# Kernel optimization log

Hardware: AMD Instinct MI355X
Metric: run time of the kernel (lower is better)

The kernel has to match this reference:

```python
"""Hybrid streaming-encoder block: parallel head groups (forgetting attention + differential attention)
sharing one combined input projection and one output projection, then a memory cross-attention
sub-layer, then a squared-ReLU MLP, all pre-RMSNorm with plain residual adds, then a final RMSNorm.

Inputs:  x   (BATCH, SEQ, D_MODEL) float32 residual stream
         mem (BATCH, N_MEM, D_MODEL) float32 fixed memory tokens
         per-layer parameters stacked on a leading DEPTH axis; one shared T5 relative bias table.
Output:  (BATCH, SEQ, D_MODEL)
"""
import math
import jax, jax.numpy as jnp
from jax import lax

D_MODEL = 4096
BATCH = 4
SEQ = 4096
DEPTH = 1

CHUNK = 64
Q_BLOCK = 128
HEAD_DIM = 128
MIX_WIDTH = D_MODEL
H_FOX = (MIX_WIDTH // 2) // HEAD_DIM
H_DIFF = (MIX_WIDTH // 2) // (2 * HEAD_DIM)
N_BUCKETS = 32
MAX_DISTANCE = 128
N_MEM = 256
H_MEM = 4
MEM_HEAD_DIM = D_MODEL // H_MEM
D_FF = 4 * D_MODEL
NORM_EPS = 1e-6
SUBLN_EPS = 1e-5
NEG_INF = -1e30

W_FOX_Q = H_FOX * HEAD_DIM
W_FOX_K = H_FOX * HEAD_DIM
W_FOX_V = H_FOX * HEAD_DIM
W_FOX_F = H_FOX
W_DIFF_Q = H_DIFF * 2 * HEAD_DIM
W_DIFF_K = H_DIFF * 2 * HEAD_DIM
W_DIFF_V = H_DIFF * 2 * HEAD_DIM
IN_WIDTH = W_FOX_Q + W_FOX_K + W_FOX_V + W_FOX_F + W_DIFF_Q + W_DIFF_K + W_DIFF_V


def rms_norm(x, g, eps=NORM_EPS):
    xf = x.astype(jnp.float32)
    y = xf * lax.rsqrt(jnp.mean(xf * xf, axis=-1, keepdims=True) + eps)
    return (y * g.astype(jnp.float32)).astype(x.dtype)


def split_offsets():
    widths = [W_FOX_Q, W_FOX_K, W_FOX_V, W_FOX_F, W_DIFF_Q, W_DIFF_K, W_DIFF_V]
    offs, acc = [], 0
    for w in widths[:-1]:
        acc += w
        offs.append(acc)
    return offs


def t5_bucket(rel):
    """Bidirectional T5 bucket of rel = key_pos - query_pos (int32) -> [0, N_BUCKETS)."""
    half = N_BUCKETS // 2
    max_exact = half // 2
    ret = jnp.where(rel > 0, half, 0)
    n = jnp.abs(rel)
    nf = jnp.maximum(n, 1).astype(jnp.float32)
    large = max_exact + (jnp.log(nf / max_exact) / math.log(MAX_DISTANCE / max_exact)
                         * (half - max_exact)).astype(jnp.int32)
    large = jnp.minimum(large, half - 1)
    return ret + jnp.where(n < max_exact, n, large)


def forgetting_attention(q, k, v, log_f):
    """FoX: softmax(q k^T / sqrt(d) + c[t] - c[s]) v, c = cumsum(log f); per-frame causal s <= t.
    q, k, v: (B, S, H, Dh); log_f: (B, S, H) float32."""
    B, S, H, Dh = q.shape
    nb = S // Q_BLOCK
    cum = jnp.cumsum(log_f, axis=1).transpose(0, 2, 1)
    cum_b = cum.reshape(B, H, nb, Q_BLOCK).transpose(2, 0, 1, 3)
    q_b = q.reshape(B, nb, Q_BLOCK, H, Dh).transpose(1, 0, 2, 3, 4)
    kf = k.astype(jnp.float32)
    kpos = jnp.arange(S)
    scale = Dh ** -0.5

    def block(args):
        i, qi, ci = args
        qpos = i * Q_BLOCK + jnp.arange(Q_BLOCK)
        logits = jnp.einsum('bqhd,bkhd->bhqk', qi.astype(jnp.float32), kf) * scale
        logits = logits + (ci[..., :, None] - cum[:, :, None, :])
        mask = kpos[None, :] <= qpos[:, None]
        logits = jnp.where(mask, logits, NEG_INF)
        p = jax.nn.softmax(logits, axis=-1).astype(v.dtype)
        return jnp.einsum('bhqk,bkhd->bqhd', p, v)

    out = lax.map(block, (jnp.arange(nb), q_b, cum_b))
    return out.transpose(1, 0, 2, 3, 4).reshape(B, S, H, Dh)


def differential_attention(q, k, v, lam, rel_bias, g_subln, lambda_init):
    """Diff attention: (softmax(q1 k1^T/sqrt(d) + b) - lam * softmax(q2 k2^T/sqrt(d) + b)) v,
    b = shared T5 relative bias, chunk-causal mask; then per-head RMSNorm * (1 - lambda_init).
    q, k: (B, S, H, 2, Dh); v: (B, S, H, 2*Dh)."""
    B, S, H, _, Dh = q.shape
    nb = S // Q_BLOCK
    q_b = q.reshape(B, nb, Q_BLOCK, H, 2, Dh).transpose(1, 0, 2, 3, 4, 5)
    kf = k.astype(jnp.float32)
    kpos = jnp.arange(S)
    scale = Dh ** -0.5

    def block(args):
        i, qi = args
        qpos = i * Q_BLOCK + jnp.arange(Q_BLOCK)
        bias = rel_bias[t5_bucket(kpos[None, :] - qpos[:, None])]
        bias = bias.transpose(2, 0, 1).astype(jnp.float32)
        logits = jnp.einsum('bqhcd,bkhcd->bchqk', qi.astype(jnp.float32), kf) * scale + bias
        mask = (kpos // CHUNK)[None, :] <= (qpos // CHUNK)[:, None]
        logits = jnp.where(mask, logits, NEG_INF)
        p = jax.nn.softmax(logits, axis=-1)
        a = p[:, 0] - lam * p[:, 1]
        return jnp.einsum('bhqk,bkhe->bqhe', a.astype(v.dtype), v)

    out = lax.map(block, (jnp.arange(nb), q_b))
    out = out.transpose(1, 0, 2, 3, 4).reshape(B, S, H, 2 * Dh)
    out = rms_norm(out, g_subln, eps=SUBLN_EPS)
    return out * (1.0 - lambda_init)


def memory_cross_attention(c, m, wq, wk, wv, wo):
    """c: (B, S, D) normalised stream; m: (B, M, D) normalised memory."""
    B, S, _ = c.shape
    M = m.shape[1]
    q = (c @ wq).reshape(B, S, H_MEM, MEM_HEAD_DIM)
    k = (m @ wk).reshape(B, M, H_MEM, MEM_HEAD_DIM)
    v = (m @ wv).reshape(B, M, H_MEM, MEM_HEAD_DIM)
    logits = jnp.einsum('bqhd,bmhd->bhqm', q.astype(jnp.float32), k.astype(jnp.float32)) * MEM_HEAD_DIM ** -0.5
    p = jax.nn.softmax(logits, axis=-1).astype(v.dtype)
    o = jnp.einsum('bhqm,bmhd->bqhd', p, v).reshape(B, S, H_MEM * MEM_HEAD_DIM)
    return o @ wo


def setup_inputs(seed: int = 0) -> dict:
    key = jax.random.key(seed)
    ks = jax.random.split(key, 24)
    D, L = D_MODEL, DEPTH

    def nrm(k, shape, scale):
        return jax.random.normal(k, shape, jnp.float32) * scale

    def gain(k, shape):
        return 1.0 + 0.02 * jax.random.normal(k, shape, jnp.float32)

    return {
        "x": nrm(ks[0], (BATCH, SEQ, D), 1.0),
        "mem": nrm(ks[1], (BATCH, N_MEM, D), 1.0),
        "g_mix": gain(ks[2], (L, D)),
        "w_in": nrm(ks[3], (L, D, IN_WIDTH), D ** -0.5),
        "b_forget": 2.0 + 0.1 * jax.random.normal(ks[4], (L, H_FOX), jnp.float32),
        "lambda_q1": nrm(ks[5], (L, HEAD_DIM), 0.1),
        "lambda_k1": nrm(ks[6], (L, HEAD_DIM), 0.1),
        "lambda_q2": nrm(ks[7], (L, HEAD_DIM), 0.1),
        "lambda_k2": nrm(ks[8], (L, HEAD_DIM), 0.1),
        "g_subln": gain(ks[9], (L, 2 * HEAD_DIM)),
        "rel_bias": nrm(ks[10], (N_BUCKETS, H_DIFF), 0.5),
        "w_out": nrm(ks[11], (L, MIX_WIDTH, D), MIX_WIDTH ** -0.5),
        "g_cross": gain(ks[12], (L, D)),
        "g_mem": gain(ks[13], (L, D)),
        "wq_mem": nrm(ks[14], (L, D, H_MEM * MEM_HEAD_DIM), D ** -0.5),
        "wk_mem": nrm(ks[15], (L, D, H_MEM * MEM_HEAD_DIM), D ** -0.5),
        "wv_mem": nrm(ks[16], (L, D, H_MEM * MEM_HEAD_DIM), D ** -0.5),
        "wo_mem": nrm(ks[17], (L, H_MEM * MEM_HEAD_DIM, D), (H_MEM * MEM_HEAD_DIM) ** -0.5),
        "g_mlp": gain(ks[18], (L, D)),
        "w_up": nrm(ks[19], (L, D, D_FF), D ** -0.5),
        "w_down": nrm(ks[20], (L, D_FF, D), D_FF ** -0.5),
        "g_final": gain(ks[21], (D,)),
    }


def reference(x, mem, g_mix, w_in, b_forget, lambda_q1, lambda_k1, lambda_q2, lambda_k2,
              g_subln, rel_bias, w_out, g_cross, g_mem, wq_mem, wk_mem, wv_mem, wo_mem,
              g_mlp, w_up, w_down, g_final):
    B, S, _ = x.shape
    offs = split_offsets()
    h = x
    for l in range(DEPTH):
        a = rms_norm(h, g_mix[l])
        proj = a @ w_in[l]
        q_f, k_f, v_f, f_logit, q_d, k_d, v_d = jnp.split(proj, offs, axis=-1)

        log_f = jax.nn.log_sigmoid((f_logit + b_forget[l]).astype(jnp.float32))
        fox = forgetting_attention(q_f.reshape(B, S, H_FOX, HEAD_DIM),
                                   k_f.reshape(B, S, H_FOX, HEAD_DIM),
                                   v_f.reshape(B, S, H_FOX, HEAD_DIM), log_f)

        lambda_init = 0.8 - 0.6 * math.exp(-0.3 * l)
        lam = (jnp.exp(jnp.sum(lambda_q1[l].astype(jnp.float32) * lambda_k1[l].astype(jnp.float32)))
               - jnp.exp(jnp.sum(lambda_q2[l].astype(jnp.float32) * lambda_k2[l].astype(jnp.float32)))
               + lambda_init)
        diff = differential_attention(q_d.reshape(B, S, H_DIFF, 2, HEAD_DIM),
                                      k_d.reshape(B, S, H_DIFF, 2, HEAD_DIM),
                                      v_d.reshape(B, S, H_DIFF, 2 * HEAD_DIM),
                                      lam, rel_bias, g_subln[l], lambda_init)

        mixed = jnp.concatenate([fox.reshape(B, S, W_FOX_V), diff.reshape(B, S, W_DIFF_V)], axis=-1)
        h = h + mixed @ w_out[l]

        h = h + memory_cross_attention(rms_norm(h, g_cross[l]), rms_norm(mem, g_mem[l]),
                                       wq_mem[l], wk_mem[l], wv_mem[l], wo_mem[l])

        u = rms_norm(h, g_mlp[l]) @ w_up[l]
        h = h + jnp.square(jax.nn.relu(u)) @ w_down[l]
    return rms_norm(h, g_final)
```

## Files before the change

### kernel.hip

```cpp
#include <hip/hip_runtime.h>
#include <cstdio>
#include <cstdint>

#ifndef PROBE_DUP_MASK
#define PROBE_DUP_MASK 0
#endif
#ifndef MK_PER_PHASE
#define MK_PER_PHASE 0
#endif

namespace pg8 {
#define PG8_LAS __attribute__((address_space(3)))
typedef unsigned short bf16_t;
typedef short bf16x8 __attribute__((ext_vector_type(8)));
typedef float f32x4 __attribute__((ext_vector_type(4)));
typedef float f32x2 __attribute__((ext_vector_type(2)));
typedef unsigned u32x4 __attribute__((ext_vector_type(4)));
typedef unsigned u32x2 __attribute__((ext_vector_type(2)));
constexpr int BM = 256, BK = 64, HALF = 128, HTB = HALF * BK * 2, STAGE_BYTES = 8 * HTB, NXCD = 8, WGM = 8;

__host__ __device__ __forceinline__ int lds_byte(int r, int c) { const int st = (r >> 4) * 2 + (c >> 5), rr = r & 15, cc = c & 31, ob = rr * 64 + cc * 2; return st * 1024 + (ob ^ (((ob >> 9) & 1) << 5)); }
__host__ __device__ __forceinline__ void stage_rc(int b, int& R, int& C) { const int st = b / 1024, sb = b % 1024, swz = sb ^ (((sb >> 9) & 1) << 5); R = (st >> 1) * 16 + swz / 64; C = (st & 1) * 32 + (swz % 64) / 2; }
__host__ __device__ __forceinline__ int perm32(int rho) { const int n = rho >> 4, i = rho & 15; return 8 * (i >> 2) + 4 * n + (i & 3); }

struct Unit { int pm, pn; };

struct StaticOrder {
    int nM, nN, nwg, G, c;
    __host__ __device__ __forceinline__ void init(int M, int N, int G_, int c_) { nM = M / BM; nN = N / BM; nwg = nM * nN; G = G_; c = c_; }
    __host__ __device__ __forceinline__ bool next(int i, Unit& u) const {
        const long L = (long)i * G + c; if (L >= nwg) return false;
        int wgid = (int)L; { const int q = nwg / NXCD, r = nwg % NXCD, xcd = wgid % NXCD, off = wgid / NXCD; wgid = (xcd < r ? xcd * (q + 1) : r * (q + 1) + (xcd - r) * q) + off; }
        const int nig = WGM * nN, gid = wgid / nig, fm = gid * WGM, gsz = (nM - fm) < WGM ? (nM - fm) : WGM;
        u.pm = fm + ((wgid % nig) % gsz); u.pn = (wgid % nig) / gsz; return true;
    }
};

__device__ __forceinline__ unsigned cvt_pk_bf16(float lo, float hi) { unsigned r; asm volatile("v_cvt_pk_bf16_f32 %0, %1, %2" : "=v"(r) : "v"(lo), "v"(hi)); return r; }
__device__ __forceinline__ int hw_lane() { unsigned l; asm volatile("v_mbcnt_lo_u32_b32 %0, -1, 0\n\tv_mbcnt_hi_u32_b32 %0, -1, %0" : "=v"(l)); return (int)(l & 63u); }

template <bool ABLK, bool BBLK> struct MapPlainT {
    const char* A; const char* Bt; int lda, ldb, K;
    __device__ __forceinline__ unsigned blk(int R, int C) const { return (unsigned)(((R >> 4) * (K / 32) + (C >> 5)) * 1024 + ((R & 15) * 32 + (C & 31)) * 2); }
    __device__ __forceinline__ unsigned voffA(int R, int C) const { return ABLK ? blk(R, C) : (unsigned)(R * lda + C) * 2u; }
    __device__ __forceinline__ size_t kstepA() const { return ABLK ? (size_t)2048 : (size_t)(BK * 2); }
    __device__ __forceinline__ size_t hstepA() const { return ABLK ? (size_t)8 * (K / 32) * 1024 : (size_t)HALF * lda * 2; }
    __device__ __forceinline__ unsigned voffB(int R, int C) const { return BBLK ? blk(R, C) : (unsigned)(R * ldb + C) * 2u; }
    __device__ __forceinline__ size_t kstepB() const { return BBLK ? (size_t)2048 : (size_t)(BK * 2); }
    __device__ __forceinline__ size_t hstepB() const { return BBLK ? (size_t)8 * (K / 32) * 1024 : (size_t)HALF * ldb * 2; }
    __device__ __forceinline__ const char* a_base(const Unit& u) const { return A + (ABLK ? (size_t)u.pm * 16 * (K / 32) * 1024 : (size_t)u.pm * 256 * lda * 2); }
    __device__ __forceinline__ const char* b_base(const Unit& u) const { return Bt + (BBLK ? (size_t)u.pn * 16 * (K / 32) * 1024 : (size_t)u.pn * 256 * ldb * 2); }
};
typedef MapPlainT<false, false> MapPlain;
typedef MapPlainT<false, true> MapPlainB;
typedef MapPlainT<true, true> MapPlainAB;
struct MapBlkA {
// ... 592 lines not shown
        _Pragma("unroll") for (int j_ = 0; j_ < 4; ++j_) DMA16(g_ + j_ * 4096 + voff, vdst0 + (VB_) * SHM_V + j_ * 4096);                 \
        _Pragma("unroll") for (int j_ = 0; j_ < 4; ++j_) DMA16(g_ + (VHALF_B + j_ * 4096) + voff, vdst1 + (VB_) * SHM_V + j_ * 4096); } while (0)
__device__ __forceinline__ float dpp_xor1(float v) { return __int_as_float(__builtin_amdgcn_mov_dpp(__float_as_int(v), 0xB1, 0xF, 0xF, true)); }
__device__ __forceinline__ float half_sum32(float v) {
    v += __int_as_float(__builtin_amdgcn_mov_dpp(__float_as_int(v), 0xB1, 0xF, 0xF, true));
    v += __int_as_float(__builtin_amdgcn_mov_dpp(__float_as_int(v), 0x4E, 0xF, 0xF, true));
    v += __int_as_float(__builtin_amdgcn_mov_dpp(__float_as_int(v), 0x141, 0xF, 0xF, true));
    v += __int_as_float(__builtin_amdgcn_mov_dpp(__float_as_int(v), 0x140, 0xF, 0xF, true));
    { auto rr = __builtin_amdgcn_permlane16_swap(__float_as_uint(v), __float_as_uint(v), false, false); v = __uint_as_float(rr[0]) + __uint_as_float(rr[1]); }
    return v;
}
__device__ __forceinline__ void dattn_prime(const BlockRef& cur, char* lds, PG8_LAS unsigned char* ldsL, DSeam& S, const int wid_) {
    const int wid = wid_ & 7, lane = pg8::hw_lane(), tid = wid * 64 + lane, r32 = lane & 31, hi = lane >> 5;
    D_LANE_OFFS(); (void)voff; (void)vdst0; (void)vdst1;
    char* qsl = lds + D_OFF_Q + wid * ((8 - DQR) * 1024) + lane * 16;
#pragma unroll
    for (int d0 = 0; d0 < DQR; ++d0) S.qr[d0] = ld8(cur.Q + (size_t)(wid * QBLK + r32) * D + d0 * 16 + hi * 8);
#pragma unroll
    for (int d0 = DQR; d0 < 8; ++d0) { const bf16x8 t = ld8(cur.Q + (size_t)(wid * QBLK + r32) * D + d0 * 16 + hi * 8); *(bf16x8*)(qsl + (d0 - DQR) * 1024) = t; }
    if (grp == 0) DMA_K(cur.K, cur.kb0, 0);
    S.tb = 0; if (tid < 64) *(f32x4*)((float*)(lds + OFF_TAB) + tid * 4) = *(const f32x4*)(cur.tab + tid * 4);
    VMW(); __syncthreads();
    if (grp == 1) __syncthreads();
}
constexpr int D_OFF_CV = D_LDS_BYTES;
constexpr int CV_N = 4096, CV_KBLK = 512;
struct CvState { const float* src; bf16* dst; int next, end, hist; };
#define CV_DMA(h, par) do { const int it_ = (h) >> 1, kh_ = (h) & 1, nbk_ = CV_N >> 6, kb_ = it_ / nbk_, nb_ = it_ - kb_ * nbk_, wv_ = wid & 3;                   \
        const char* g_ = (const char*)(cv.src + (size_t)(64 * kb_ + 32 * kh_ + 8 * wv_) * CV_N + 64 * nb_);                                             \
        const unsigned off_ = (unsigned)(((lane >> 4) * CV_N + 4 * ((lane & 15) ^ (4 * wv_))) * 4);       \
        PG8_LAS unsigned char* l_ = ldsL + D_OFF_CV + (par) * 8192 + wv_ * 2048;                                                                         \
        __builtin_amdgcn_global_load_lds((const unsigned*)(g_ + off_), (PG8_LAS unsigned*)l_, 16, 0, 0);                                                 \
        __builtin_amdgcn_global_load_lds((const unsigned*)(g_ + (size_t)CV_N * 16 + off_), (PG8_LAS unsigned*)(l_ + 1024), 16, 0, 0); } while (0)
#define CV_CONVERT(h, par) do { const int it_ = (h) >> 1, kh_ = (h) & 1, nbk_ = CV_N >> 6, kb_ = it_ / nbk_, nb_ = it_ - kb_ * nbk_, wv_ = wid & 3;               \
        const int nl_ = lane >> 2, kg_ = lane & 3, ch_ = ((16 * wv_ + nl_) >> 2) ^ (4 * kg_);                                                            \
        const float* s_ = (const float*)(lds + D_OFF_CV + (par) * 8192 + kg_ * 2048 + ch_ * 16 + (nl_ & 3) * 4);         \
        float v_[8]; _Pragma("unroll") for (int j_ = 0; j_ < 8; ++j_) v_[j_] = s_[j_ * 64];                                                              \
        u32x4 o_; o_[0] = cvtpk(v_[0], v_[1]); o_[1] = cvtpk(v_[2], v_[3]); o_[2] = cvtpk(v_[4], v_[5]); o_[3] = cvtpk(v_[6], v_[7]);                     \
        *(u32x4*)(cv.dst + ((size_t)(4 * nb_ + wv_) * CV_KBLK + 2 * kb_ + kh_) * 512 + lane * 8) = o_; } while (0)
__device__ __forceinline__ void cv_finish(CvState& cv, char* lds, PG8_LAS unsigned char* ldsL, const int wid_) {
    const int wid = wid_ & 7, lane = pg8::hw_lane(), grp = wid >> 2;
    if (cv.hist & 1) { const int h_ = cv.next - 1; if (grp == 1) VMW(); __syncthreads(); if (grp == 1) CV_CONVERT(h_, h_ & 1); __syncthreads(); cv.hist = 0; }
    while (cv.next < cv.end) { const int h_ = cv.next++; if (grp == 1) { CV_DMA(h_, 0); VMW(); } __syncthreads(); if (grp == 1) CV_CONVERT(h_, 0); __syncthreads(); }
}
__device__ __forceinline__ void dattn_finish(const int wid_) { if (((wid_ & 7) >> 2) == 0) __syncthreads(); }
#define KRD(dst, a, off) asm volatile("ds_read_b128 %0, %1 offset:%2" : "=v"(dst) : "v"(a), "i"(off) : "memory")
#define TRD(dst, a, off) asm volatile("ds_read_b64_tr_b16 %0, %1 offset:%2" : "=v"(dst) : "v"(a), "i"(off) : "memory")
#define LGKW1(n, x) asm volatile("s_waitcnt lgkmcnt(%1)" : "+v"(x) : "i"(n) : "memory")
#define LGKW2(n, x, y) asm volatile("s_waitcnt lgkmcnt(%2)" : "+v"(x), "+v"(y) : "i"(n) : "memory")
#define MFMA(a, b, c) __builtin_amdgcn_mfma_f32_32x32x16_bf16(a, b, c, 0, 0, 0)
#define VCAT(l, h) ((bf16x8){l[0], l[1], l[2], l[3], h[0], h[1], h[2], h[3]})
#define ZERO16 ((f32x16){0.f, 0.f, 0.f, 0.f, 0.f, 0.f, 0.f, 0.f, 0.f, 0.f, 0.f, 0.f, 0.f, 0.f, 0.f, 0.f})
#define DM_QKPV(KB_, VB_) do { \
        KRD(ks0, ka0, (KB_) * SHM_K + 0); \
        KRD(ks1, ka0, (KB_) * SHM_K + 8192); \
        KRD(ks2, ka1, (KB_) * SHM_K + 0); \
        KRD(ks3, ka1, (KB_) * SHM_K + 8192); \
        KRD(ks4, ka2, (KB_) * SHM_K + 0); \
        KRD(ks5, ka2, (KB_) * SHM_K + 8192); \
        KRD(qs0, qa, 0); \
        KRD(qs1, qa, 1024); \
        LGKW1(7, ks0); pX0 = MFMA(ks0, S.qr[0], ZERO16); SBAR(); \
        KRD(ks0, ka3, (KB_) * SHM_K + 0); \
        LGKW1(7, ks1); pX1 = MFMA(ks1, S.qr[0], ZERO16); SBAR(); \
        KRD(ks1, ka3, (KB_) * SHM_K + 8192); \
        LGKW1(7, ks2); pX0 = MFMA(ks2, S.qr[1], pX0); SBAR(); \
// ... 166 lines not shown
        TRD(vl5, vb1, (VB_) * SHM_V + 12800); TRD(vh5, vb1, (VB_) * SHM_V + 14848); \
        LGKW2(10, vl0, vh0); o[4] = MFMA(pa2, VCAT(vl0, vh0), o[4]); SBAR(); \
        TRD(vl0, vb1, (VB_) * SHM_V + 1024); TRD(vh0, vb1, (VB_) * SHM_V + 3072); \
        LGKW2(10, vl1, vh1); o[4] = MFMA(pa3, VCAT(vl1, vh1), o[4]); SBAR(); \
        TRD(vl1, vb1, (VB_) * SHM_V + 5120); TRD(vh1, vb1, (VB_) * SHM_V + 7168); \
        LGKW2(10, vl2, vh2); o[5] = MFMA(pa0, VCAT(vl2, vh2), o[5]); SBAR(); \
        TRD(vl2, vb1, (VB_) * SHM_V + 9216); TRD(vh2, vb1, (VB_) * SHM_V + 11264); \
        LGKW2(10, vl3, vh3); o[5] = MFMA(pa1, VCAT(vl3, vh3), o[5]); SBAR(); \
        TRD(vl3, vb1, (VB_) * SHM_V + 13312); TRD(vh3, vb1, (VB_) * SHM_V + 15360); \
        LGKW2(10, vl4, vh4); o[5] = MFMA(pa2, VCAT(vl4, vh4), o[5]); SBAR(); \
        TRD(vl4, vb1, (VB_) * SHM_V + 1536); TRD(vh4, vb1, (VB_) * SHM_V + 3584); \
        LGKW2(10, vl5, vh5); o[5] = MFMA(pa3, VCAT(vl5, vh5), o[5]); SBAR(); \
        TRD(vl5, vb1, (VB_) * SHM_V + 5632); TRD(vh5, vb1, (VB_) * SHM_V + 7680); \
        LGKW2(10, vl0, vh0); o[6] = MFMA(pa0, VCAT(vl0, vh0), o[6]); SBAR(); \
        TRD(vl0, vb1, (VB_) * SHM_V + 9728); TRD(vh0, vb1, (VB_) * SHM_V + 11776); \
        LGKW2(10, vl1, vh1); o[6] = MFMA(pa1, VCAT(vl1, vh1), o[6]); SBAR(); \
        TRD(vl1, vb1, (VB_) * SHM_V + 13824); TRD(vh1, vb1, (VB_) * SHM_V + 15872); \
        LGKW2(10, vl2, vh2); o[6] = MFMA(pa2, VCAT(vl2, vh2), o[6]); SBAR(); \
        LGKW2(8, vl3, vh3); o[6] = MFMA(pa3, VCAT(vl3, vh3), o[6]); SBAR(); \
        LGKW2(6, vl4, vh4); o[7] = MFMA(pa0, VCAT(vl4, vh4), o[7]); SBAR(); \
        LGKW2(4, vl5, vh5); o[7] = MFMA(pa1, VCAT(vl5, vh5), o[7]); SBAR(); \
        LGKW2(2, vl0, vh0); o[7] = MFMA(pa2, VCAT(vl0, vh0), o[7]); SBAR(); \
        LGKW2(0, vl1, vh1); o[7] = MFMA(pa3, VCAT(vl1, vh1), o[7]); SBAR(); } while (0)
__device__ __forceinline__ void dattn_block(const BlockRef& cur, const BlockRef& nxt, char* lds, PG8_LAS unsigned char* ldsL, DSeam& S, CvState& cv, const int wid_) {
    const int wid = wid_ & 7, lane = pg8::hw_lane(), tid = wid * 64 + lane, r32 = lane & 31, hi = lane >> 5;
    constexpr int ldo = 2048;
    const int NT = cur.P0 / KVBLK + 4;
    const int qlo = cur.P0 + wid * QBLK, row = qlo + r32, qlo_m = qlo | 63, qm = (row | 63) - 4 * hi;
    char* K_lds = lds + 2 * SHM_V;
    float* ws = (float*)(lds + OFF_SCR) + wid * 64; float* li_l = ws, * al_l = ws + 32;
    const float* tl = (const float*)(lds + OFF_TAB + S.tb * 1024) + (192 + 4 * hi - row);
    const char* qsl = lds + D_OFF_Q + wid * ((8 - DQR) * 1024) + lane * 16;
    D_LANE_OFFS();
    float m_reg = -1e30f, l_reg = 0; f32x16 o[8] = {};
    const int vb0 = (int)(uintptr_t)lds + v_rd_base(lane), vb1 = vb0 + D_OFF_V1;
    const bf16* Kh = cur.K; const bf16* Vh = cur.V;
    f32x16 pX0, pX1; bf16x8 pa0, pa1, pa2, pa3;
    bf16x8 ks0, ks1, ks2, ks3, ks4, ks5, qs0, qs1; s16x4 vl0, vl1, vl2, vl3, vl4, vl5, vh0, vh1, vh2, vh3, vh4, vh5;
    const int ka0 = (int)(uintptr_t)K_lds + KSWZ(r32, (0 * 16 + hi * 8) * 2), ka1 = (int)(uintptr_t)K_lds + KSWZ(r32, (1 * 16 + hi * 8) * 2), ka2 = (int)(uintptr_t)K_lds + KSWZ(r32, (2 * 16 + hi * 8) * 2), ka3 = (int)(uintptr_t)K_lds + KSWZ(r32, (3 * 16 + hi * 8) * 2);
    const int qa = (int)(uintptr_t)qsl;
#define RESC(a) do { if (__any((a) < 1.f)) { if (hi == 0) al_l[r32] = (a); asm volatile("s_waitcnt lgkmcnt(0)" ::: "memory");              \
                     for (int d_ = 0; d_ < 8; ++d_) for (int r = 0; r < 16; ++r) o[d_][r] *= al_l[crow(r, hi)]; } } while (0)
#define DSOFT(t) do { const int kb_ = (t) * KVBLK;                                                                           \
        if (kb_ >= qlo - 153 && kb_ <= qlo_m) diff_bias(pX0, pX1, tl, kb_);                                                  \
        if (kb_ + KVBLK - 1 > qlo_m) mask_tile(pX0, pX1, qm - kb_);                                                          \
        float mn_, al_; partialSM(pX0, pX1, m_reg, mn_, al_); RESC(al_); finishSM(pX0, pX1, al_, l_reg, pa0, pa1, pa2, pa3); } while (0)
#define DSTEP(t, KB) do {                                                                                                     \
        const bool cvi_ = cv.next < cv.end, cvl_ = (cv.hist & 1) != 0; const int cvh_ = cv.next;     \
        if (grp == 0) { if ((t) + 1 < NT) DMA_K(Kh, ((t) + 1) * KVBLK, (KB) ^ 1);                                             \
                        DMA_V(Vh, (t) * KVBLK, KB); }                                                                         \
        else if (cvi_) CV_DMA(cvh_, cvh_ & 1);                                                                                \
        SBAR(); DM_QKPV(KB, (KB) ^ 1);                                                                                        \
        SBAR(); if (grp == 1 && cvl_) { const int n_ = ((cv.hist >> 1) & 1) + (cvi_ ? 2 : 0);     \
                    if (n_ == 3) VMWN(3); else if (n_ == 2) VMWN(2); else if (n_ == 1) VMWN(1); else VMW(); }                 \
        asm volatile("s_waitcnt lgkmcnt(0)" ::: "memory"); __builtin_amdgcn_s_barrier(); SBAR();                              \
        DSOFT(t);                                                                                                             \
        if (grp == 1 && cvl_) CV_CONVERT(cvh_ - 1, (cvh_ - 1) & 1);                                                           \
        cv.hist = (cvi_ ? 1 : 0) | (cvl_ ? 2 : 0); if (cvi_) ++cv.next;                                                       \
        if (grp == 0) VMW();                                                                                                  \
        __syncthreads(); } while (0)
    if (grp == 0) { DMA_K(Kh, KVBLK, 1); DMA_V(Vh, 0, 0); }
    SBAR(); DM_QK(0);
    SBAR(); asm volatile("s_waitcnt lgkmcnt(0)" ::: "memory"); __builtin_amdgcn_s_barrier(); SBAR();
    DSOFT(0);
    if (grp == 0) VMW();
    __syncthreads();
    for (int t = 1; t < NT; t += 2) {
        DSTEP(t, 1);
        if (t + 1 < NT) DSTEP(t + 1, 0);
    }
    if (grp == 0) DMA_K(nxt.K, nxt.kb0, 0);
    { const char* qg_ = (const char*)(nxt.Q + (size_t)(wid * QBLK + r32) * D + hi * 8);
      PG8_LAS unsigned char* const qd_ = ldsL + D_OFF_Q + wid * ((8 - DQR) * 1024);
#pragma unroll
      for (int d0 = DQR; d0 < 8; ++d0) DMA16(qg_ + d0 * 32, qd_ + (d0 - DQR) * 1024); }
    f32x4 tn0 = {0.f, 0.f, 0.f, 0.f}; if (wid == 0) tn0 = *(const f32x4*)(nxt.tab + lane * 4);
    SBAR();
    DM_PV(1);
    SBAR();
    if (hi == 0) li_l[r32] = l_reg; asm volatile("s_waitcnt lgkmcnt(0)" ::: "memory");
    { unsigned* sw = (unsigned*)cur.scr + (size_t)wid * 4096 + lane * 4;
// ... 63 lines not shown
#undef MFMA
#undef VCAT
#undef ZERO16
#undef DMA16
#undef D_LANE_OFFS
#undef DMA_K
#undef DMA_V
#undef ROW
#undef VMW
#undef VMWN
#undef SLOAD_H
#undef SWRITE_HK
#undef SWRITE_HV
#undef SWRITE_H
}

constexpr int NWAVES = 8;
constexpr int BATCH = 4, SEQ = 4096, DM = 4096, TOK = BATCH * SEQ;
constexpr int NQKV = 12288, INW = 12304, FOFF = 6144;
constexpr int NMEM = 256, MROWS = BATCH * NMEM, DFF = 16384;
constexpr int MHALF = TOK / 2;
constexpr float NORM_EPS = 1e-6f, SUBLN_EPS = 1e-5f;
constexpr int N_PHASES = 11;
constexpr int CV_ITEMS = 64;

constexpr size_t MiB = 1u << 20;
constexpr size_t WS_CTL = 0, CTL_ZERO_BYTES = 1 * MiB;
constexpr size_t WS_WUP = 1 * MiB;
constexpr size_t WS_WDN = WS_WUP + (size_t)DFF * DM * 2;
constexpr size_t WS_WIN = WS_WDN + (size_t)DM * DFF * 2;
constexpr size_t WS_WOUT = WS_WIN + (size_t)NQKV * DM * 2;
constexpr size_t WS_WKV = WS_WOUT + (size_t)DM * DM * 2;
constexpr size_t WS_W2 = WS_WKV + (size_t)2 * DM * DM * 2;
constexpr size_t WS_U = WS_WIN;
constexpr size_t WS_XB = WS_W2 + (size_t)DM * 2 * DM * 2;
constexpr size_t WS_QKV = WS_XB + (size_t)TOK * DM * 2;
constexpr size_t WS_HB = WS_QKV;
constexpr size_t WS_U2 = WS_HB + (size_t)TOK * DM * 2;
constexpr size_t WS_MB = WS_QKV + (size_t)TOK * NQKV * 2;
constexpr size_t WS_KVM = WS_MB + (size_t)MROWS * DM * 2;
constexpr size_t WS_C2 = WS_KVM + (size_t)MROWS * 2 * DM * 2;
constexpr size_t WS_RX = WS_C2 + (size_t)8192 * DM * 2;
constexpr size_t WS_LOGF = WS_RX + (size_t)TOK * 4;
constexpr size_t WS_NCS = WS_LOGF + (size_t)TOK * 16 * 4;
constexpr size_t WS_DTAB = WS_NCS + (size_t)64 * 4096 * 4;
constexpr size_t WS_PART1 = WS_DTAB + 8192;
constexpr size_t WS_PART2 = WS_PART1 + (size_t)TOK * 64 * 4;
constexpr size_t WS_PART3 = WS_PART2 + (size_t)TOK * 64 * 4;
constexpr size_t WS_XB0 = WS_PART3 + (size_t)TOK * 64 * 4;
constexpr size_t WS_END = WS_XB0 + (size_t)TOK * DM * 2;
static_assert(WS_U + (size_t)MHALF * DFF * 2 <= WS_XB, "U half overlays the dead weight copies");
static_assert(WS_U2 + (size_t)MHALF * DFF * 2 <= WS_MB, "h and the second U half overlay QKV");
constexpr int CW_BAR = 4096;
constexpr int CW_KN = 16384;

constexpr int RING_OFF = 0, RING_BYTES = 131072, TSCR_BYTES = 64 * 65 * 4;
constexpr int LDS_BYTES = 163840;
constexpr int LDSCTL_OFF = LDS_BYTES - 2048, MISC_OFF = LDSCTL_OFF + 320, RTAB_OFF = LDSCTL_OFF + 1024;
static_assert(att::LDS_BYTES <= LDSCTL_OFF && att::D_OFF_CV + 16384 <= LDSCTL_OFF, "attention scratch below the LDS control words");

#define GAS __attribute__((address_space(1)))
#define LAS __attribute__((address_space(3)))
typedef unsigned short bf16;
typedef unsigned v4u __attribute__((ext_vector_type(4)));
typedef unsigned v2u __attribute__((ext_vector_type(2)));
typedef float f32x4 __attribute__((ext_vector_type(4)));
#define LDS_WAIT() asm volatile("s_waitcnt lgkmcnt(0)" ::: "memory")
#define VM_WAIT() asm volatile("s_waitcnt vmcnt(0)" ::: "memory")
__device__ __forceinline__ unsigned f2bf(float f) { unsigned u = __builtin_bit_cast(unsigned, f); return (u + 0x7fffu + ((u >> 16) & 1u)) >> 16; }
__device__ __forceinline__ unsigned pk2(float lo, float hi) { return f2bf(lo) | (f2bf(hi) << 16); }

#define XB_TMO      128
#define XB_XCNT(j)  (256  + 64 * (j))
#define XB_XSUB(j)  (1280 + 64 * (j))
#define XB_XGEN(j)  (2304 + 64 * (j))
#define XB_TOP      3328
#define XB_TOPGEN   3392
#define XCD_BAR_WORDS 3456
#define XB_SPIN_CAP (1u << 18)
__device__ __forceinline__ unsigned xb_ld(unsigned* p)              { return __hip_atomic_load(p, __ATOMIC_RELAXED, __HIP_MEMORY_SCOPE_AGENT); }
__device__ __forceinline__ unsigned xb_add(unsigned* p, unsigned v) { return __hip_atomic_fetch_add(p, v, __ATOMIC_RELAXED, __HIP_MEMORY_SCOPE_AGENT); }
__device__ __forceinline__ unsigned xb_xcc_id() { return (unsigned)__builtin_amdgcn_s_getreg((3 << 11) | 20) & 0xFu; }
// ... 237 lines not shown
        WSBASE();
        pg8::MapPlainAB g{(const char*)XB0, (const char*)WinT, DM, DM, DM}; pg8::StaticOrder S; S.init(TOK, NQKV, F.G, (int)blockIdx.x);
        pg8::Unit u0; int pm0 = -1; if (S.next(0, u0)) pm0 = u0.pm;
        LAS float* rtab = (LAS float*)(F.lds + RTAB_OFF);
        if (pm0 >= 0 && TID < 256) rtab[TID] = RX[pm0 * 256 + TID];
        __syncthreads();
        pg8::EpiQKV E{QKV, RX, rtab, pm0, F.ctl + CW_KN};
        pg8::gemm_phase<pg8::MapPlainAB, pg8::EpiQKV, pg8::StaticOrder, true, true>(F.lds + RING_OFF, g, S, E, F.wave);
    }

    if (IN(2)) {
        WSBASE(); const float* const rel_bias = INP(10);
        {   pg8::MapPlain g{(const char*)MB, (const char*)WkvT, DM, DM, DM}; pg8::StaticOrder S; S.init(MROWS, 2 * DM, F.G, (int)blockIdx.x);
            pg8::EpiBf16 E{KVM, 2 * DM, 1.0f, 0};
            pg8::gemm_phase<pg8::MapPlain, pg8::EpiBf16, pg8::StaticOrder, true, true>(F.lds + RING_OFF, g, S, E, F.wave); }
        {
            const float* const w_out = INP(11); const float* const wq_mem = INP(14); const float* const wo_mem = INP(17); const float* const w_up = INP(19); const float* const w_down = INP(20);
            const float* const g_cross = INP(12); const float* const g_mlp = INP(18);
            const bool big = F.G > 128, late = big && (int)blockIdx.x < 128;
            const int nconv = big ? (late ? 128 : F.G - 128) : F.G, myc = big ? (late ? (int)blockIdx.x : (int)blockIdx.x - 128) : (int)blockIdx.x;
            {
                LAS float* scr = (LAS float*)(F.lds + RING_OFF + F.wave * TSCR_BYTES);
                constexpr int I_SQ = (DM / 64) * (DM / 64), I_UP = (DM / 64) * (DFF / 64), I_DN = (DFF / 64) * (DM / 64), I_WQ = DM * DM / 512;
                const int nd3 = (CV_ITEMS * F.G <= I_DN) ? CV_ITEMS * F.G : I_DN;
                const int NITEMS = 2 * I_SQ + I_UP + I_DN - nd3;
                const int it_lo = !big ? 0 : (late ? (NITEMS / 5) * 4 : 0), it_hi = !big ? NITEMS : (late ? NITEMS : (NITEMS / 5) * 4);
                const int wq_lo = !big ? 0 : (late ? (I_WQ / 5) * 4 : 0), wq_hi = !big ? I_WQ : (late ? I_WQ : (I_WQ / 5) * 4);
#define P2_DECODE(T, r0) do { int r_ = (r0);                                                                                           \
            if (r_ < I_SQ) (T) = titem_blk(w_out, DM, DM, WoutT, r_, nullptr);                                                             \
            else if (r_ < 2 * I_SQ) (T) = titem_mat(wo_mem, DM, W2, 2 * DM, DM, r_ - I_SQ, nullptr);                                          \
            else if (r_ < 2 * I_SQ + I_UP) (T) = titem_blk(w_up, DM, DFF, WupT, r_ - 2 * I_SQ, g_mlp);                                     \
            else (T) = titem_blk(w_down, DFF, DM, WdnT, r_ - 2 * I_SQ - I_UP + nd3, nullptr); } while (0)
                TITEM_LOOP(it_lo + myc * NWAVES + F.wave, it_hi, nconv * NWAVES, P2_DECODE);
#undef P2_DECODE
                {
                    const int st_ = nconv * NWAVES;
                    for (int r0 = wq_lo + myc * NWAVES + F.wave; r0 < wq_hi; r0 += 4 * st_) {
                        f32x4 a[4], b[4]; float gc[4];
#pragma unroll
                        for (int u = 0; u < 4; ++u) { const int r = r0 + u * st_; if (r < wq_hi) { const int e = r * 512 + LANE * 8;
                            a[u] = __builtin_nontemporal_load((const f32x4*)(wq_mem + e)); b[u] = __builtin_nontemporal_load((const f32x4*)(wq_mem + e + 4)); gc[u] = g_cross[e >> 12]; } }
#pragma unroll
                        for (int u = 0; u < 4; ++u) { const int r = r0 + u * st_; if (r < wq_hi) { const int e = r * 512 + LANE * 8, d = e >> 12, c = e & 4095;
                            const f32x4 x0 = a[u] * gc[u], x1 = b[u] * gc[u];
                            v4u o; o.x = pk2(x0[0], x0[1]); o.y = pk2(x0[2], x0[3]); o.z = pk2(x1[0], x1[1]); o.w = pk2(x1[2], x1[3]);
                            *(GAS v4u*)(W2 + (size_t)d * 8192 + c) = o; } } } }
                __syncthreads();
            }
        }
        for (int job = F.G - 1 - (int)blockIdx.x; job < 65; job += F.G) {
            if (job < 64) {
                const int b = job >> 4, h = job & 15; LAS float* wt = (LAS float*)(F.lds + RING_OFF);
                float v[8]; const int s0 = TID * 8;
#pragma unroll
                for (int i = 0; i < 8; ++i) v[i] = LOGF[(size_t)(b * SEQ + s0 + i) * 16 + h];
// ... 21 lines not shown
    }

    if (IN(3)) {
        WSBASE(); float* const outp = (float*)karg_ptr<8 * 22>();
        auto fox_ref = [&](int L, int pass) { const int hu = L >> 3, xx = (L < 256) ? (L & 7) : 7 - (L & 7), b = hu >> 4, h = hu & 15, qb = pass ? 15 - xx : xx; att::BlockRef r;
            const float* knp = (const float*)(F.ctl + CW_KN) + hu * 4; r.kmax2 = 1.05f * ((knp[0] + knp[1]) + (knp[2] + knp[3]));
            r.Q = QKV + ((size_t)(b * 96 + h) * SEQ + (size_t)qb * 256) * 128; r.K = QKV + (size_t)(b * 96 + 16 + h) * SEQ * 128; r.V = QKV + (size_t)(b * 96 + 32 + h) * SEQ * 128;
            r.O = XB + ((size_t)(b * SEQ + qb * 256)) * DM + h * 128; r.tab = NCS + (size_t)hu * SEQ; r.P0 = qb * 256; r.kb0 = qb * 256 + 192; r.tabn = qb * 256 + 256; return r; };
        const float* const lq1 = INP(5); const float* const lk1 = INP(6); const float* const lq2 = INP(7); const float* const lk2 = INP(8); const float* const g_subln = INP(9);
        float lam = 0.f;
        auto dif_ref = [&](int L, int k) { const int hu = (L - 512) >> 3, xx = L & 7, b = hu >> 3, hd = hu & 7, c = k & 1, qb = (k >> 1) ? 15 - xx : xx; att::BlockRef r;
            r.Q = QKV + ((size_t)(b * 96 + 48 + hd * 2 + c) * SEQ + (size_t)qb * 256) * 128; r.K = QKV + (size_t)(b * 96 + 64 + hd * 2 + c) * SEQ * 128; r.V = QKV + (size_t)(b * 96 + 80 + hd * 2) * SEQ * 128;
            r.O = XB + ((size_t)(b * SEQ + qb * 256)) * DM + 2048 + hd * 256; r.tab = DTAB + hd * 256; r.P0 = qb * 256; r.kb0 = 0; r.kmax2 = 0.f; r.tabn = 256;
            r.c = c; r.lam = lam; r.gs = g_subln; r.scr = outp + (size_t)F.vcu * 65536; return r; };
        int nA = 0, nT = 0; for (int L = F.vcu; L < 768; L += F.G) { ++nT; if (L < 512) ++nA; }
        const int nD = nT - nA;
        auto ref = [&](int k) { const int L = F.vcu + (k >> 1) * F.G; return fox_ref(L, k & 1); };
        auto dref = [&](int k) { const int L = F.vcu + (nA + (k >> 2)) * F.G; return dif_ref(L, k & 3); };
        if (nA > 0) {
            att::Seam S; att::BlockRef cur = ref(0);
            att::attn_prime(cur, (char*)lds + RING_OFF, S, F.wave);
            for (int k = 0; k < 2 * nA; ++k) { const att::BlockRef nxt = ref(k + 1 < 2 * nA ? k + 1 : k); att::attn_block<0>(cur, nxt, (char*)lds + RING_OFF, S, F.wave); cur = nxt; }
        }
        att::CvState cv{INP(20), WdnT, 2 * CV_ITEMS * F.vcu, 2 * CV_ITEMS * (F.vcu + 1), 0};
        if (nD > 0) {
            lam = expf(wave_sum(lq1[LANE] * lk1[LANE] + lq1[LANE + 64] * lk1[LANE + 64])) - expf(wave_sum(lq2[LANE] * lk2[LANE] + lq2[LANE + 64] * lk2[LANE + 64])) + 0.2f;
            att::DSeam S; att::BlockRef cur = dref(0);
            att::dattn_prime(cur, (char*)lds + RING_OFF, F.lds + RING_OFF, S, F.wave);
            for (int k = 0; k < 4 * nD; ++k) { const att::BlockRef nxt = dref(k + 1 < 4 * nD ? k + 1 : k); att::dattn_block(cur, nxt, (char*)lds + RING_OFF, F.lds + RING_OFF, S, cv, F.wave); cur = nxt; }
            att::dattn_finish(F.wave);
        }
        __syncthreads();
        att::cv_finish(cv, (char*)lds + RING_OFF, F.lds + RING_OFF, F.wave);
        if (BOTH(3)) GRID_BAR();
    }


    if (IN(5)) {
        WSBASE();
        {   pg8::MapPlainB g{(const char*)XB, (const char*)WoutT, DM, DM, DM}; pg8::StaticOrder S; S.init(TOK, DM, F.G, (int)blockIdx.x);
            pg8::EpiRes<true, true, true, true> E{XB0, HB, DM, PART1, 0};
            pg8::gemm_phase<pg8::MapPlainB, pg8::EpiRes<true, true, true, true>, pg8::StaticOrder, true, true>(F.lds + RING_OFF, g, S, E, F.wave); }
        {   pg8::MapAbsorb g{(const char*)KVM, (const char*)W2, 2 * DM, 2 * DM, 1024}; pg8::StaticOrder S; S.init(8192, DM, F.G, (int)blockIdx.x);
            pg8::EpiBf16 E{C2, DM, 0.03125f, 16};
            pg8::gemm_phase<pg8::MapAbsorb, pg8::EpiBf16, pg8::StaticOrder, true, true>(F.lds + RING_OFF, g, S, E, F.wave); }
        if (BOTH(5)) GRID_BAR();
    }

    if (IN(6)) {
        WSBASE();
        pg8::MapBatchBA g{(const char*)HB, (const char*)C2, DM, DM, DM, (size_t)1024 * DM * 2}; pg8::StaticOrder S; S.init(TOK, 1024, F.G, (int)blockIdx.x);
        pg8::EpiSoftmax E{XB, 1024, PART1, NORM_EPS};
        pg8::gemm_phase<pg8::MapBatchBA, pg8::EpiSoftmax, pg8::StaticOrder, false, true>(F.lds + RING_OFF, g, S, E, F.wave);
        if (BOTH(6)) GRID_BAR();
    }

    if (IN(7)) {
        WSBASE();
        pg8::MapBatchB g{(const char*)XB, (const char*)(C2 + (size_t)4096 * DM), 1024, DM, 1024, (size_t)1024 * 2}; pg8::StaticOrder S; S.init(TOK, DM, F.G, (int)blockIdx.x);
        pg8::EpiRes<true, true, true, true> E{HB, HB, DM, PART2, 0};
        pg8::gemm_phase<pg8::MapBatchB, pg8::EpiRes<true, true, true, true>, pg8::StaticOrder, true, true>(F.lds + RING_OFF, g, S, E, F.wave);
        if (BOTH(7)) GRID_BAR();
    }

    if (IN(8)) {
        WSBASE();
        pg8::MapPlainAB g{(const char*)HB, (const char*)WupT, DM, DM, DM}; pg8::StaticOrder S; S.init(TOK, DFF, F.G, (int)blockIdx.x);
        pg8::Unit u0; int pm0 = -1; if (S.next(0, u0)) pm0 = u0.pm;
        LAS float* rtab = (LAS float*)(F.lds + RTAB_OFF);
        if (pm0 >= 0) pg8::row_rstd_table(rtab, PART2, pm0 * 256, NORM_EPS, TID);
        pg8::EpiRelu2 E{Ub, Ub2, DFF, PART2, 0, NORM_EPS, rtab, pm0};
        pg8::gemm_phase<pg8::MapPlainAB, pg8::EpiRelu2, pg8::StaticOrder, true, true>(F.lds + RING_OFF, g, S, E, F.wave);
        if (BOTH(8)) GRID_BAR();
    }
    if (IN(9)) {
        WSBASE();
        pg8::MapBlkA g{(const char*)Ub, (const char*)Ub2, (const char*)WdnT, DFF, DFF}; pg8::StaticOrder S; S.init(TOK, DM, F.G, (int)blockIdx.x);
        pg8::EpiRes<true, true, true, false> E{HB, XB0, DM, PART3, 0};
        pg8::gemm_phase<pg8::MapBlkA, pg8::EpiRes<true, true, true, false>, pg8::StaticOrder, true, true>(F.lds + RING_OFF, g, S, E, F.wave);
        if (BOTH(9)) GRID_BAR();
    }

    if (IN(10)) {
        WSBASE(); float* const outp = (float*)karg_ptr<8 * 22>(); const float* const g_final = INP(21);
        unsigned bad = 0u;
        if (!MK_PER_PHASE) bad = __hip_atomic_load(F.ctl + CW_BAR + XB_TMO, __ATOMIC_RELAXED, __HIP_MEMORY_SCOPE_AGENT);
        const float poison = bad ? __builtin_nanf("") : 1.0f;
        for (int m = gw; m < TOK; m += NGW) {
            const float ssq = wave_sum(PART3[(size_t)m * 64 + LANE]);
            const float rs = poison / sqrtf(ssq * (1.0f / DM) + NORM_EPS);
            const pg8::u32x4* hr = (const pg8::u32x4*)(XB0 + (size_t)m * DM) + LANE; f32x4* orow = (f32x4*)(outp + (size_t)m * DM) + 2 * LANE;
            pg8::u32x4 w[8];
#pragma unroll
            for (int j = 0; j < 8; ++j) w[j] = __builtin_nontemporal_load(hr + 64 * j);
#pragma unroll
            for (int j = 0; j < 8; ++j) { const f32x4 g0 = *((const f32x4*)g_final + 2 * LANE + 128 * j), g1 = *((const f32x4*)g_final + 2 * LANE + 128 * j + 1);
                const f32x4 a = {__uint_as_float(w[j].x << 16), __uint_as_float(w[j].x & 0xffff0000u), __uint_as_float(w[j].y << 16), __uint_as_float(w[j].y & 0xffff0000u)};
                const f32x4 b = {__uint_as_float(w[j].z << 16), __uint_as_float(w[j].z & 0xffff0000u), __uint_as_float(w[j].w << 16), __uint_as_float(w[j].w & 0xffff0000u)};
                orow[128 * j] = a * rs * g0; orow[128 * j + 1] = b * rs * g1; } }
    }
// ... 31 lines not shown
```

Measured before the change: 6.567 ms.

## Drop w_down conversion overlap from diff-attention and rebalance weight-conversion split

Removes the scheme that converted part of the fp32 w_down weights to bf16 inside the differential-attention loop using spare LDS and the idle wave group. All w_down conversion goes back to the earlier transpose/convert phase, and the big/late split of conversion items changes from 4/5 to 2/3. LDS allocation shrinks, which may allow better occupancy, and the down-projection GEMM uses a group-M swizzle of 4 instead of 8. The trade is losing the overlap of conversion with attention in exchange for a simpler attention inner loop with fewer barriers and waits.

```diff
diff --git a/kernel.hip b/kernel.hip
--- a/kernel.hip
+++ b/kernel.hip
@@ -26,12 +26,12 @@
 struct Unit { int pm, pn; };
 
 struct StaticOrder {
-    int nM, nN, nwg, G, c;
+    int nM, nN, nwg, G, c, wgm = WGM;
     __host__ __device__ __forceinline__ void init(int M, int N, int G_, int c_) { nM = M / BM; nN = N / BM; nwg = nM * nN; G = G_; c = c_; }
     __host__ __device__ __forceinline__ bool next(int i, Unit& u) const {
         const long L = (long)i * G + c; if (L >= nwg) return false;
         int wgid = (int)L; { const int q = nwg / NXCD, r = nwg % NXCD, xcd = wgid % NXCD, off = wgid / NXCD; wgid = (xcd < r ? xcd * (q + 1) : r * (q + 1) + (xcd - r) * q) + off; }
-        const int nig = WGM * nN, gid = wgid / nig, fm = gid * WGM, gsz = (nM - fm) < WGM ? (nM - fm) : WGM;
+        const int nig = wgm * nN, gid = wgid / nig, fm = gid * wgm, gsz = (nM - fm) < wgm ? (nM - fm) : wgm;
         u.pm = fm + ((wgid % nig) % gsz); u.pn = (wgid % nig) / gsz; return true;
     }
 };
@@ -670,26 +670,6 @@
     S.tb = 0; if (tid < 64) *(f32x4*)((float*)(lds + OFF_TAB) + tid * 4) = *(const f32x4*)(cur.tab + tid * 4);
     VMW(); __syncthreads();
     if (grp == 1) __syncthreads();
-}
-constexpr int D_OFF_CV = D_LDS_BYTES;
-constexpr int CV_N = 4096, CV_KBLK = 512;
-struct CvState { const float* src; bf16* dst; int next, end, hist; };
-#define CV_DMA(h, par) do { const int it_ = (h) >> 1, kh_ = (h) & 1, nbk_ = CV_N >> 6, kb_ = it_ / nbk_, nb_ = it_ - kb_ * nbk_, wv_ = wid & 3;                   \
-        const char* g_ = (const char*)(cv.src + (size_t)(64 * kb_ + 32 * kh_ + 8 * wv_) * CV_N + 64 * nb_);                                             \
-        const unsigned off_ = (unsigned)(((lane >> 4) * CV_N + 4 * ((lane & 15) ^ (4 * wv_))) * 4);       \
-        PG8_LAS unsigned char* l_ = ldsL + D_OFF_CV + (par) * 8192 + wv_ * 2048;                                                                         \
-        __builtin_amdgcn_global_load_lds((const unsigned*)(g_ + off_), (PG8_LAS unsigned*)l_, 16, 0, 0);                                                 \
-        __builtin_amdgcn_global_load_lds((const unsigned*)(g_ + (size_t)CV_N * 16 + off_), (PG8_LAS unsigned*)(l_ + 1024), 16, 0, 0); } while (0)
-#define CV_CONVERT(h, par) do { const int it_ = (h) >> 1, kh_ = (h) & 1, nbk_ = CV_N >> 6, kb_ = it_ / nbk_, nb_ = it_ - kb_ * nbk_, wv_ = wid & 3;               \
-        const int nl_ = lane >> 2, kg_ = lane & 3, ch_ = ((16 * wv_ + nl_) >> 2) ^ (4 * kg_);                                                            \
-        const float* s_ = (const float*)(lds + D_OFF_CV + (par) * 8192 + kg_ * 2048 + ch_ * 16 + (nl_ & 3) * 4);         \
-        float v_[8]; _Pragma("unroll") for (int j_ = 0; j_ < 8; ++j_) v_[j_] = s_[j_ * 64];                                                              \
-        u32x4 o_; o_[0] = cvtpk(v_[0], v_[1]); o_[1] = cvtpk(v_[2], v_[3]); o_[2] = cvtpk(v_[4], v_[5]); o_[3] = cvtpk(v_[6], v_[7]);                     \
-        *(u32x4*)(cv.dst + ((size_t)(4 * nb_ + wv_) * CV_KBLK + 2 * kb_ + kh_) * 512 + lane * 8) = o_; } while (0)
-__device__ __forceinline__ void cv_finish(CvState& cv, char* lds, PG8_LAS unsigned char* ldsL, const int wid_) {
-    const int wid = wid_ & 7, lane = pg8::hw_lane(), grp = wid >> 2;
-    if (cv.hist & 1) { const int h_ = cv.next - 1; if (grp == 1) VMW(); __syncthreads(); if (grp == 1) CV_CONVERT(h_, h_ & 1); __syncthreads(); cv.hist = 0; }
-    while (cv.next < cv.end) { const int h_ = cv.next++; if (grp == 1) { CV_DMA(h_, 0); VMW(); } __syncthreads(); if (grp == 1) CV_CONVERT(h_, 0); __syncthreads(); }
 }
 __device__ __forceinline__ void dattn_finish(const int wid_) { if (((wid_ & 7) >> 2) == 0) __syncthreads(); }
 #define KRD(dst, a, off) asm volatile("ds_read_b128 %0, %1 offset:%2" : "=v"(dst) : "v"(a), "i"(off) : "memory")
@@ -902,7 +882,7 @@
         LGKW2(4, vl5, vh5); o[7] = MFMA(pa1, VCAT(vl5, vh5), o[7]); SBAR(); \
         LGKW2(2, vl0, vh0); o[7] = MFMA(pa2, VCAT(vl0, vh0), o[7]); SBAR(); \
         LGKW2(0, vl1, vh1); o[7] = MFMA(pa3, VCAT(vl1, vh1), o[7]); SBAR(); } while (0)
-__device__ __forceinline__ void dattn_block(const BlockRef& cur, const BlockRef& nxt, char* lds, PG8_LAS unsigned char* ldsL, DSeam& S, CvState& cv, const int wid_) {
+__device__ __forceinline__ void dattn_block(const BlockRef& cur, const BlockRef& nxt, char* lds, PG8_LAS unsigned char* ldsL, DSeam& S, const int wid_) {
     const int wid = wid_ & 7, lane = pg8::hw_lane(), tid = wid * 64 + lane, r32 = lane & 31, hi = lane >> 5;
     constexpr int ldo = 2048;
     const int NT = cur.P0 / KVBLK + 4;
@@ -926,17 +906,11 @@
         if (kb_ + KVBLK - 1 > qlo_m) mask_tile(pX0, pX1, qm - kb_);                                                          \
         float mn_, al_; partialSM(pX0, pX1, m_reg, mn_, al_); RESC(al_); finishSM(pX0, pX1, al_, l_reg, pa0, pa1, pa2, pa3); } while (0)
 #define DSTEP(t, KB) do {                                                                                                     \
-        const bool cvi_ = cv.next < cv.end, cvl_ = (cv.hist & 1) != 0; const int cvh_ = cv.next;     \
         if (grp == 0) { if ((t) + 1 < NT) DMA_K(Kh, ((t) + 1) * KVBLK, (KB) ^ 1);                                             \
                         DMA_V(Vh, (t) * KVBLK, KB); }                                                                         \
-        else if (cvi_) CV_DMA(cvh_, cvh_ & 1);                                                                                \
         SBAR(); DM_QKPV(KB, (KB) ^ 1);                                                                                        \
-        SBAR(); if (grp == 1 && cvl_) { const int n_ = ((cv.hist >> 1) & 1) + (cvi_ ? 2 : 0);     \
-                    if (n_ == 3) VMWN(3); else if (n_ == 2) VMWN(2); else if (n_ == 1) VMWN(1); else VMW(); }                 \
-        asm volatile("s_waitcnt lgkmcnt(0)" ::: "memory"); __builtin_amdgcn_s_barrier(); SBAR();                              \
+        SBAR(); asm volatile("s_waitcnt lgkmcnt(0)" ::: "memory"); __builtin_amdgcn_s_barrier(); SBAR();                      \
         DSOFT(t);                                                                                                             \
-        if (grp == 1 && cvl_) CV_CONVERT(cvh_ - 1, (cvh_ - 1) & 1);                                                           \
-        cv.hist = (cvi_ ? 1 : 0) | (cvl_ ? 2 : 0); if (cvi_) ++cv.next;                                                       \
         if (grp == 0) VMW();                                                                                                  \
         __syncthreads(); } while (0)
     if (grp == 0) { DMA_K(Kh, KVBLK, 1); DMA_V(Vh, 0, 0); }
@@ -1046,7 +1020,6 @@
 constexpr int MHALF = TOK / 2;
 constexpr float NORM_EPS = 1e-6f, SUBLN_EPS = 1e-5f;
 constexpr int N_PHASES = 11;
-constexpr int CV_ITEMS = 64;
 
 constexpr size_t MiB = 1u << 20;
 constexpr size_t WS_CTL = 0, CTL_ZERO_BYTES = 1 * MiB;
@@ -1079,9 +1052,9 @@
 constexpr int CW_KN = 16384;
 
 constexpr int RING_OFF = 0, RING_BYTES = 131072, TSCR_BYTES = 64 * 65 * 4;
-constexpr int LDS_BYTES = 163840;
+constexpr int LDS_BYTES = 147456;
 constexpr int LDSCTL_OFF = LDS_BYTES - 2048, MISC_OFF = LDSCTL_OFF + 320, RTAB_OFF = LDSCTL_OFF + 1024;
-static_assert(att::LDS_BYTES <= LDSCTL_OFF && att::D_OFF_CV + 16384 <= LDSCTL_OFF, "attention scratch below the LDS control words");
+static_assert(att::LDS_BYTES <= LDSCTL_OFF && att::D_LDS_BYTES <= LDSCTL_OFF, "attention scratch below the LDS control words");
 
 #define GAS __attribute__((address_space(1)))
 #define LAS __attribute__((address_space(3)))
@@ -1365,15 +1338,14 @@
             {
                 LAS float* scr = (LAS float*)(F.lds + RING_OFF + F.wave * TSCR_BYTES);
                 constexpr int I_SQ = (DM / 64) * (DM / 64), I_UP = (DM / 64) * (DFF / 64), I_DN = (DFF / 64) * (DM / 64), I_WQ = DM * DM / 512;
-                const int nd3 = (CV_ITEMS * F.G <= I_DN) ? CV_ITEMS * F.G : I_DN;
-                const int NITEMS = 2 * I_SQ + I_UP + I_DN - nd3;
-                const int it_lo = !big ? 0 : (late ? (NITEMS / 5) * 4 : 0), it_hi = !big ? NITEMS : (late ? NITEMS : (NITEMS / 5) * 4);
-                const int wq_lo = !big ? 0 : (late ? (I_WQ / 5) * 4 : 0), wq_hi = !big ? I_WQ : (late ? I_WQ : (I_WQ / 5) * 4);
+                constexpr int NITEMS = 2 * I_SQ + I_UP + I_DN;
+                const int it_lo = !big ? 0 : (late ? (NITEMS / 3) * 2 : 0), it_hi = !big ? NITEMS : (late ? NITEMS : (NITEMS / 3) * 2);
+                const int wq_lo = !big ? 0 : (late ? (I_WQ / 3) * 2 : 0), wq_hi = !big ? I_WQ : (late ? I_WQ : (I_WQ / 3) * 2);
 #define P2_DECODE(T, r0) do { int r_ = (r0);                                                                                           \
             if (r_ < I_SQ) (T) = titem_blk(w_out, DM, DM, WoutT, r_, nullptr);                                                             \
             else if (r_ < 2 * I_SQ) (T) = titem_mat(wo_mem, DM, W2, 2 * DM, DM, r_ - I_SQ, nullptr);                                          \
             else if (r_ < 2 * I_SQ + I_UP) (T) = titem_blk(w_up, DM, DFF, WupT, r_ - 2 * I_SQ, g_mlp);                                     \
-            else (T) = titem_blk(w_down, DFF, DM, WdnT, r_ - 2 * I_SQ - I_UP + nd3, nullptr); } while (0)
+            else (T) = titem_blk(w_down, DFF, DM, WdnT, r_ - 2 * I_SQ - I_UP, nullptr); } while (0)
                 TITEM_LOOP(it_lo + myc * NWAVES + F.wave, it_hi, nconv * NWAVES, P2_DECODE);
 #undef P2_DECODE
                 {
@@ -1441,16 +1413,13 @@
             att::attn_prime(cur, (char*)lds + RING_OFF, S, F.wave);
             for (int k = 0; k < 2 * nA; ++k) { const att::BlockRef nxt = ref(k + 1 < 2 * nA ? k + 1 : k); att::attn_block<0>(cur, nxt, (char*)lds + RING_OFF, S, F.wave); cur = nxt; }
         }
-        att::CvState cv{INP(20), WdnT, 2 * CV_ITEMS * F.vcu, 2 * CV_ITEMS * (F.vcu + 1), 0};
         if (nD > 0) {
             lam = expf(wave_sum(lq1[LANE] * lk1[LANE] + lq1[LANE + 64] * lk1[LANE + 64])) - expf(wave_sum(lq2[LANE] * lk2[LANE] + lq2[LANE + 64] * lk2[LANE + 64])) + 0.2f;
             att::DSeam S; att::BlockRef cur = dref(0);
             att::dattn_prime(cur, (char*)lds + RING_OFF, F.lds + RING_OFF, S, F.wave);
-            for (int k = 0; k < 4 * nD; ++k) { const att::BlockRef nxt = dref(k + 1 < 4 * nD ? k + 1 : k); att::dattn_block(cur, nxt, (char*)lds + RING_OFF, F.lds + RING_OFF, S, cv, F.wave); cur = nxt; }
+            for (int k = 0; k < 4 * nD; ++k) { const att::BlockRef nxt = dref(k + 1 < 4 * nD ? k + 1 : k); att::dattn_block(cur, nxt, (char*)lds + RING_OFF, F.lds + RING_OFF, S, F.wave); cur = nxt; }
             att::dattn_finish(F.wave);
         }
-        __syncthreads();
-        att::cv_finish(cv, (char*)lds + RING_OFF, F.lds + RING_OFF, F.wave);
         if (BOTH(3)) GRID_BAR();
     }
 
@@ -1494,7 +1463,7 @@
     }
     if (IN(9)) {
         WSBASE();
-        pg8::MapBlkA g{(const char*)Ub, (const char*)Ub2, (const char*)WdnT, DFF, DFF}; pg8::StaticOrder S; S.init(TOK, DM, F.G, (int)blockIdx.x);
+        pg8::MapBlkA g{(const char*)Ub, (const char*)Ub2, (const char*)WdnT, DFF, DFF}; pg8::StaticOrder S; S.init(TOK, DM, F.G, (int)blockIdx.x); S.wgm = 4;
         pg8::EpiRes<true, true, true, false> E{HB, XB0, DM, PART3, 0};
         pg8::gemm_phase<pg8::MapBlkA, pg8::EpiRes<true, true, true, false>, pg8::StaticOrder, true, true>(F.lds + RING_OFF, g, S, E, F.wave);
         if (BOTH(9)) GRID_BAR();
```

Result: no change. 6.518 ms (median of 3 runs) (-0.7%).
